# Kernel optimization log

Hardware: AMD Instinct MI355X
Metric: run time of the kernel (lower is better)

Reference implementation:

```python
"""Hybrid chunk-causal streaming encoder block (Hymba-style parallel head groups).

Each layer does the following:
  h = h + 1/2 * SwiGLU_a(RMSNorm(h))                     (macaron half-step FFN, before mixing)
  n = RMSNorm(h); z = n @ W_in                          (one combined projection, columns split by group)
  [GLA group | Retention group] -> concat -> @ W_out     (parallel head groups)
  h = h + mix
  h = h + 1/2 * SwiGLU_b(RMSNorm(h))                     (macaron half-step FFN, after mixing)
  h = h + sigmoid(RMSNorm(h) @ W_g) * (p[i] @ W_p)       (per-layer input embedding)
The stack ends with a final RMSNorm.

Both mixers are chunk-causal with CHUNK = 64. Inside a chunk every frame reads every frame,
using a symmetric decay over distance. Across chunks a forward recurrence over chunk states is used.

Inputs:  x (BATCH, SEQ, D_MODEL), p (DEPTH, BATCH, SEQ, PLE_DIM), per-layer weights stacked on DEPTH.
Output:  (BATCH, SEQ, D_MODEL)
"""
import jax, jax.numpy as jnp
from jax import lax
import numpy as np

D_MODEL = 1024
BATCH = 4
SEQ = 4096
DEPTH = 1

CHUNK = 64
PLE_DIM = 256
D_FF = 2816
MIX_WIDTH = D_MODEL
GLA_HEADS = 4
GLA_WIDTH = MIX_WIDTH // 2
GLA_DV = GLA_WIDTH // GLA_HEADS
GLA_DK = GLA_DV // 2
GLA_QK = GLA_HEADS * GLA_DK
GLA_GATE_RANK = 16
GLA_GATE_NORM = 16.0
RET_HEADS = 4
RET_WIDTH = MIX_WIDTH - GLA_WIDTH
RET_DV = RET_WIDTH // RET_HEADS
RET_DK = RET_DV // 2
RET_QK = RET_HEADS * RET_DK
ROPE_BASE = 10000.0
EPS = 1e-6
IN_COLS = 2 * GLA_QK + 2 * GLA_WIDTH + GLA_GATE_RANK + 2 * RET_QK + 2 * RET_WIDTH


def rms_norm(x, g):
    xf = x.astype(jnp.float32)
    y = xf * lax.rsqrt(jnp.mean(xf * xf, axis=-1, keepdims=True) + EPS)
    return (y * g.astype(jnp.float32)).astype(x.dtype)


def swiglu(x, w_gate, w_up, w_down):
    return (jax.nn.silu(x @ w_gate) * (x @ w_up)) @ w_down


def to_chunks(t, heads, dim):
    b, s, _ = t.shape
    return t.reshape(b, s // CHUNK, CHUNK, heads, dim).transpose(0, 3, 1, 2, 4)


def from_chunks(t):
    b, h, nc, c, d = t.shape
    return t.transpose(0, 2, 3, 1, 4).reshape(b, nc * c, h, d)


def chunk_state_scan(local_state, chunk_decay):
    """Exclusive forward recurrence over chunks: S_c = a_c * S_{c-1} + U_c.
    local_state (B,H,NC,dk,dv), chunk_decay (B,H,NC,dk,1); returns state entering each chunk."""
    def step(state, inp):
        u, a = inp
        return a * state + u, state
    xs = (jnp.moveaxis(local_state, 2, 0), jnp.moveaxis(chunk_decay, 2, 0))
    _, prev = lax.scan(step, jnp.zeros_like(local_state[:, :, 0]), xs)
    return jnp.moveaxis(prev, 0, 2)


def rope(t, heads, dim):
    b, s, _ = t.shape
    half = dim // 2
    inv = ROPE_BASE ** (-jnp.arange(half, dtype=jnp.float32) / half)
    ang = jnp.arange(s, dtype=jnp.float32)[:, None] * inv[None, :]
    cos = jnp.cos(ang)[None, :, None, :].astype(t.dtype)
    sin = jnp.sin(ang)[None, :, None, :].astype(t.dtype)
    th = t.reshape(b, s, heads, dim)
    t1, t2 = th[..., :half], th[..., half:]
    out = jnp.concatenate([t1 * cos - t2 * sin, t2 * cos + t1 * sin], axis=-1)
    return out.reshape(b, s, heads * dim)


def gla_mixer(q, k, v, r, gate_lr, w_gate_up, b_gate, g_norm):
    """Gated linear attention, chunk-causal. q,k (B,S,GLA_QK); v,r (B,S,GLA_WIDTH); gate_lr (B,S,RANK).
    weight(t,s) = prod_{u in (s,t]} alpha_u  for s <= t  (recurrence S_t = diag(alpha_t) S_{t-1} + k_t v_t^T)
    weight(t,s) = prod_{u in (t,s]} alpha_u  for s > t in the same chunk (symmetric in-chunk decay)."""
    dt = q.dtype
    b_, s_, _ = q.shape
    logit = gate_lr @ w_gate_up + b_gate
    log_a = jax.nn.log_sigmoid(logit.astype(jnp.float32)) / GLA_GATE_NORM
    cum = jnp.cumsum(to_chunks(log_a, GLA_HEADS, GLA_DK), axis=3)
    cum_last = cum[:, :, :, -1:, :]
    qc = to_chunks(q, GLA_HEADS, GLA_DK) * (GLA_DK ** -0.5)
    kc = to_chunks(k, GLA_HEADS, GLA_DK)
    vc = to_chunks(v, GLA_HEADS, GLA_DV)
    e_pos = jnp.exp(cum).astype(dt)
    e_neg = jnp.exp(-cum).astype(dt)
    q_fwd = qc * e_pos
    idx = jnp.arange(CHUNK)
    causal = idx[:, None] >= idx[None, :]
    s_fwd = jnp.einsum('bhnid,bhnjd->bhnij', q_fwd, kc * e_neg)
    s_bwd = jnp.einsum('bhnid,bhnjd->bhnij', qc * e_neg, kc * e_pos)
    scores = jnp.where(causal, s_fwd, s_bwd)
    o_intra = jnp.einsum('bhnij,bhnjv->bhniv', scores, vc)
    k_state = kc * jnp.exp(cum_last - cum).astype(dt)
    local = jnp.einsum('bhnjd,bhnjv->bhndv', k_state, vc)
    decay = jnp.exp(cum_last[:, :, :, 0, :])[..., None].astype(dt)
    prev = chunk_state_scan(local, decay)
    o_inter = jnp.einsum('bhnid,bhndv->bhniv', q_fwd, prev)
    o = rms_norm(from_chunks(o_intra + o_inter), g_norm.reshape(GLA_HEADS, GLA_DV))
    return o.reshape(b_, s_, GLA_WIDTH) * jax.nn.silu(r)


def retention_mixer(q, k, v, g, g_norm):
    """Multi-scale retention, chunkwise-recurrent form, chunk-causal with weight gamma_h^|t-s|.
    q,k (B,S,RET_QK); v,g (B,S,RET_WIDTH)."""
    dt = q.dtype
    b_, s_, _ = q.shape
    log_gamma = jnp.log(1.0 - 2.0 ** (-5.0 - jnp.arange(RET_HEADS, dtype=jnp.float32)))
    qc = to_chunks(rope(q, RET_HEADS, RET_DK), RET_HEADS, RET_DK) * (RET_DK ** -0.5)
    kc = to_chunks(rope(k, RET_HEADS, RET_DK), RET_HEADS, RET_DK)
    vc = to_chunks(v, RET_HEADS, RET_DV)
    pos = jnp.arange(CHUNK, dtype=jnp.float32)
    dist = jnp.abs(pos[:, None] - pos[None, :])
    dmask = jnp.exp(log_gamma[:, None, None] * dist)[None, :, None].astype(dt)
    scores = jnp.einsum('bhnid,bhnjd->bhnij', qc, kc) * dmask
    o_intra = jnp.einsum('bhnij,bhnjv->bhniv', scores, vc)
    k_dec = jnp.exp(log_gamma[:, None] * (CHUNK - 1 - pos)[None, :])[None, :, None, :, None].astype(dt)
    local = jnp.einsum('bhnjd,bhnjv->bhndv', kc * k_dec, vc)
    decay = jnp.broadcast_to(jnp.exp(log_gamma * CHUNK)[None, :, None, None, None].astype(dt),
                             local.shape[:-1] + (1,))
    prev = chunk_state_scan(local, decay)
    q_dec = jnp.exp(log_gamma[:, None] * (pos + 1.0)[None, :])[None, :, None, :, None].astype(dt)
    o_inter = jnp.einsum('bhnid,bhndv->bhniv', qc * q_dec, prev)
    o = rms_norm(from_chunks(o_intra + o_inter), g_norm.reshape(RET_HEADS, RET_DV))
    return o.reshape(b_, s_, RET_WIDTH) * jax.nn.silu(g)


def setup_inputs(seed: int = 0) -> dict:
    key = jax.random.key(seed)
    ks = jax.random.split(key, 21)
    f32 = jnp.float32

    def w(k, shape, fan_in):
        return jax.random.normal(k, shape, f32) * (fan_in ** -0.5)

    def gain(k, shape):
        return 1.0 + 0.02 * jax.random.normal(k, shape, f32)

    L = DEPTH
    return {
        "x": jax.random.normal(ks[0], (BATCH, SEQ, D_MODEL), f32),
        "p": jax.random.normal(ks[1], (DEPTH, BATCH, SEQ, PLE_DIM), f32),
        "g_ffn1": gain(ks[2], (L, D_MODEL)),
        "w_ffn1_gate": w(ks[3], (L, D_MODEL, D_FF), D_MODEL),
        "w_ffn1_up": w(ks[4], (L, D_MODEL, D_FF), D_MODEL),
        "w_ffn1_down": w(ks[5], (L, D_FF, D_MODEL), D_FF),
        "g_mix": gain(ks[6], (L, D_MODEL)),
        "w_in": w(ks[7], (L, D_MODEL, IN_COLS), D_MODEL),
        "w_gla_gate_up": w(ks[8], (L, GLA_GATE_RANK, GLA_QK), GLA_GATE_RANK),
        "b_gla_gate": 0.1 * jax.random.normal(ks[9], (L, GLA_QK), f32),
        "g_gla_out": gain(ks[10], (L, GLA_WIDTH)),
        "g_ret_out": gain(ks[11], (L, RET_WIDTH)),
        "w_out": w(ks[12], (L, MIX_WIDTH, D_MODEL), MIX_WIDTH),
        "g_ffn2": gain(ks[13], (L, D_MODEL)),
        "w_ffn2_gate": w(ks[14], (L, D_MODEL, D_FF), D_MODEL),
        "w_ffn2_up": w(ks[15], (L, D_MODEL, D_FF), D_MODEL),
        "w_ffn2_down": w(ks[16], (L, D_FF, D_MODEL), D_FF),
        "g_ple": gain(ks[17], (L, D_MODEL)),
        "w_ple_gate": w(ks[18], (L, D_MODEL, D_MODEL), D_MODEL),
        "w_ple_proj": w(ks[19], (L, PLE_DIM, D_MODEL), PLE_DIM),
        "g_final": gain(ks[20], (D_MODEL,)),
    }


def reference(x, p, g_ffn1, w_ffn1_gate, w_ffn1_up, w_ffn1_down, g_mix, w_in, w_gla_gate_up,
              b_gla_gate, g_gla_out, g_ret_out, w_out, g_ffn2, w_ffn2_gate, w_ffn2_up, w_ffn2_down,
              g_ple, w_ple_gate, w_ple_proj, g_final):
    sizes = [GLA_QK, GLA_QK, GLA_WIDTH, GLA_WIDTH, GLA_GATE_RANK, RET_QK, RET_QK, RET_WIDTH, RET_WIDTH]
    offsets = [int(o) for o in np.cumsum(sizes)[:-1]]
    h = x
    for i in range(DEPTH):
        h = h + 0.5 * swiglu(rms_norm(h, g_ffn1[i]), w_ffn1_gate[i], w_ffn1_up[i], w_ffn1_down[i])
        z = rms_norm(h, g_mix[i]) @ w_in[i]
        gq, gk, gv, gr, glr, rq, rk, rv, rg = jnp.split(z, offsets, axis=-1)
        y_gla = gla_mixer(gq, gk, gv, gr, glr, w_gla_gate_up[i], b_gla_gate[i], g_gla_out[i])
        y_ret = retention_mixer(rq, rk, rv, rg, g_ret_out[i])
        h = h + jnp.concatenate([y_gla, y_ret], axis=-1) @ w_out[i]
        h = h + 0.5 * swiglu(rms_norm(h, g_ffn2[i]), w_ffn2_gate[i], w_ffn2_up[i], w_ffn2_down[i])
        gate = jax.nn.sigmoid(rms_norm(h, g_ple[i]) @ w_ple_gate[i])
        h = h + gate * (p[i] @ w_ple_proj[i])
    return rms_norm(h, g_final)
```

## Files before the change

kernel.hip:

```cpp
#include <hip/hip_runtime.h>
#include <cstdio>
#include <cstdint>
namespace pg8 {
#define PG8_LAS __attribute__((address_space(3)))
typedef unsigned short bf16_t;
typedef short bf16x8 __attribute__((ext_vector_type(8)));
typedef float f32x4 __attribute__((ext_vector_type(4)));
typedef float f32x2 __attribute__((ext_vector_type(2)));
typedef unsigned u32x4 __attribute__((ext_vector_type(4)));
typedef unsigned u32x2 __attribute__((ext_vector_type(2)));
constexpr int BM = 256, BK = 64, HALF = 128, HTB = HALF * BK * 2  , STAGE_BYTES = 8 * HTB, NXCD = 8, WGM = 8;

__host__ __device__ __forceinline__ int lds_byte(int r, int c) { const int st = (r >> 4) * 2 + (c >> 5), rr = r & 15, cc = c & 31, ob = rr * 64 + cc * 2; return st * 1024 + (ob ^ (((ob >> 9) & 1) << 5)); }
__host__ __device__ __forceinline__ void stage_rc(int b, int& R, int& C) { const int st = b / 1024, sb = b % 1024, swz = sb ^ (((sb >> 9) & 1) << 5); R = (st >> 1) * 16 + swz / 64; C = (st & 1) * 32 + (swz % 64) / 2; }
__host__ __device__ __forceinline__ int perm32(int rho) { const int n = rho >> 4, i = rho & 15; return 8 * (i >> 2) + 4 * n + (i & 3); }

struct Unit { int pm, pn; };
struct Gemm { const bf16_t* A; const bf16_t* Bt; int M, N, K; };

struct StaticOrder {
    int nM, nN, nwg, G, c;
    __host__ __device__ void init(int M, int N, int G_, int c_) { nM = M / BM; nN = N / BM; nwg = nM * nN; G = G_; c = c_; }
    __host__ __device__ bool next(int i, Unit& u) const {
        const long L = (long)i * G + c; if (L >= nwg) return false;
// ... 384 lines not shown
            for (int bq = 0; bq < 2; ++bq)
#pragma unroll
                for (int r = 0; r < 16; ++r) acc[a][bq][r] = 0.f;
#pragma unroll
        for (int kj = 0; kj < 4; ++kj) { const int rb = 16 * kj + 8 * h;
            const bf16x8 a0 = tr_frag(Vt, 128, rb, rb + 4, 0, lane), a1 = tr_frag(Vt, 128, rb, rb + 4, 32, lane);
            const bf16x8 b0 = tr_frag(Kt, 128, rb, rb + 4, 0, lane), b1 = tr_frag(Kt, 128, rb, rb + 4, 32, lane);
            acc[0][0] = MFMA32(a0, b0, acc[0][0]); acc[0][1] = MFMA32(a0, b1, acc[0][1]); acc[1][0] = MFMA32(a1, b0, acc[1][0]); acc[1][1] = MFMA32(a1, b1, acc[1][1]); }
#pragma unroll
        for (int cvl = 0; cvl < 2; ++cvl)
#pragma unroll
            for (int cd = 0; cd < 2; ++cd)
#pragma unroll
                for (int r = 0; r < 16; r += 2) {
                    bf16_t* p0 = st + (size_t)(vh * 64 + 32 * cvl + crow(r, h)) * 64 + 32 * cd + c; const unsigned w = pk2(acc[cvl][cd][r], acc[cvl][cd][r + 1]);
                    p0[0] = (bf16_t)(w & 0xffffu); p0[64] = (bf16_t)(w >> 16); }
    }
}

#define MIX_FENCE() asm volatile("" ::: "memory")
template <int KIND> __device__ __forceinline__ void m3_unit(const MixPtrs& P, int u, ldsp lds, int lane) {
    asm volatile("" : "+v"(lane));
    const int c = lane & 31, h = lane >> 5;
    const int n = u & 63, hd = (u >> 6) & 3, b = u >> 8, row0 = b * SEQ + n * 64, gh = KIND * 16 + b * 4 + hd;
    const bf16_t* zq = P.Z + (size_t)row0 * ZP + (KIND == 0 ? ZC_GQ : ZC_RQ) + hd * 64;
    const bf16_t* zk = P.Z + (size_t)row0 * ZP + (KIND == 0 ? ZC_GK : ZC_RK) + hd * 64;
    const bf16_t* zv = P.Z + (size_t)row0 * ZP + (KIND == 0 ? ZC_GV : ZC_RV) + hd * 128;
    const bf16_t* zr = P.Z + (size_t)row0 * ZP + (KIND == 0 ? ZC_GR : ZC_RG) + hd * 128;
    const bf16_t* pt = P.ST + ((size_t)gh * NCH + n) * 8192;
    const float* gn = (KIND == 0 ? P.g_gla : P.g_ret) + hd * 128;
    const float* cum = P.CUM + (size_t)u * 4096 + lane * 32;
    const float lg = ret_log_gamma(hd);
    tile_to_lds<128>(zv, lds, lane);
#pragma unroll 1
    for (int ti = 0; ti < 2; ++ti) {
        const int i = 32 * ti + c;
        bf16x8 qf[4];
        const bf16_t* qrow = zq + (size_t)i * ZP;
#pragma unroll
        for (int ks = 0; ks < 4; ++ks) { u32x2 lo, hi; ld_dfrag(qrow, ks, h, lo, hi);
            if (KIND == 0) { const float* cp = cum + ti * 2048 + ks * 8; const f32x4 c0 = *(const f32x4*)cp, c1 = *(const f32x4*)(cp + 4);
                float fp[8];
#pragma unroll
                for (int e = 0; e < 4; ++e) { fp[e] = __expf(c0[e]); fp[4 + e] = __expf(c1[e]); }
                qf[ks] = scale8(lo, hi, fp);
            } else { qf[ks] = mk8(lo, hi); } }
        MIX_FENCE();
        bf16x8 spk[2][2];
#pragma unroll
        for (int tj = 0; tj < 2; ++tj) {
            f32x16 T;
            const bf16_t* krow = zk + (size_t)(32 * tj + c) * ZP;
            if (KIND == 0) {
                const bool need_f = (tj <= ti), need_b = (tj >= ti);
                f32x16 F, Bw;
#pragma unroll
                for (int r = 0; r < 16; ++r) { F[r] = 0.f; Bw[r] = 0.f; }
                if (need_f) {
#pragma unroll
                    for (int ks = 0; ks < 4; ++ks) { u32x2 lo, hi; ld_dfrag(krow, ks, h, lo, hi);
                        const float* cp = cum + tj * 2048 + ks * 8; const f32x4 c0 = *(const f32x4*)cp, c1 = *(const f32x4*)(cp + 4);
                        float fn[8];
#pragma unroll
                        for (int e = 0; e < 4; ++e) { fn[e] = __expf(-c0[e]); fn[4 + e] = __expf(-c1[e]); }
                        F = MFMA32(scale8(lo, hi, fn), qf[ks], F); if (ks & 1) MIX_FENCE(); } }
                if (need_b) {
#pragma unroll
                    for (int ks = 0; ks < 4; ++ks) { u32x2 lo, hi, ql, qh; ld_dfrag(krow, ks, h, lo, hi); ld_dfrag(qrow, ks, h, ql, qh);
                        const float* cp = cum + tj * 2048 + ks * 8; const f32x4 c0 = *(const f32x4*)cp, c1 = *(const f32x4*)(cp + 4);
                        const float* cq = cum + ti * 2048 + ks * 8; const f32x4 q0 = *(const f32x4*)cq, q1 = *(const f32x4*)(cq + 4);
                        float fp[8], fn[8];
#pragma unroll
                        for (int e = 0; e < 4; ++e) { fp[e] = __expf(c0[e]); fp[4 + e] = __expf(c1[e]); fn[e] = __expf(-q0[e]); fn[4 + e] = __expf(-q1[e]); }
                        Bw = MFMA32(scale8(lo, hi, fp), scale8(ql, qh, fn), Bw); MIX_FENCE(); } }
#pragma unroll
                for (int r = 0; r < 16; ++r) { const int j = 32 * tj + crow(r, h); T[r] = need_f ? ((need_b && i < j) ? Bw[r] : F[r]) : Bw[r]; }
            } else {
#pragma unroll
                for (int r = 0; r < 16; ++r) T[r] = 0.f;
#pragma unroll
                for (int ks = 0; ks < 4; ++ks) { u32x2 lo, hi; ld_dfrag(krow, ks, h, lo, hi); T = MFMA32(mk8(lo, hi), qf[ks], T); }
#pragma unroll
                for (int r = 0; r < 16; ++r) { const int j = 32 * tj + crow(r, h); const int dist = i >= j ? i - j : j - i; T[r] *= __expf(lg * (float)dist); }
            }
            spk[tj][0] = pack_step(T, 0); spk[tj][1] = pack_step(T, 1);
            MIX_FENCE();
        }
        f32x16 acc[4];
#pragma unroll
        for (int cv = 0; cv < 4; ++cv) {
#pragma unroll
            for (int r = 0; r < 16; ++r) acc[cv][r] = 0.f;
#pragma unroll
            for (int ks = 0; ks < 4; ++ks) { u32x2 lo, hi; ld_dfrag(pt + (size_t)(32 * cv + c) * 64, ks, h, lo, hi); acc[cv] = MFMA32(mk8(lo, hi), qf[ks], acc[cv]); }
            MIX_FENCE();
        }
        if (KIND == 1) { const float qd = __expf(lg * (float)(i + 1));
#pragma unroll
            for (int cv = 0; cv < 4; ++cv)
#pragma unroll
                for (int r = 0; r < 16; ++r) acc[cv][r] *= qd; }
#pragma unroll
        for (int cv = 0; cv < 4; ++cv) {
#pragma unroll
            for (int tj = 0; tj < 2; ++tj)
#pragma unroll
                for (int s = 0; s < 2; ++s) { const int rb = 32 * tj + 16 * s + 4 * h; acc[cv] = MFMA32(tr_frag(lds, 256, rb, rb + 8, 32 * cv, lane), spk[tj][s], acc[cv]); }
            MIX_FENCE();
        }
        float ss = 0.f;
#pragma unroll
        for (int cv = 0; cv < 4; ++cv)
#pragma unroll
            for (int r = 0; r < 16; ++r) ss += acc[cv][r] * acc[cv][r];
        ss += __shfl_xor(ss, 32);
        const float rs = 1.0f / sqrtf(ss * (1.0f / 128.0f) + pg8::RMS_EPS);
        bf16_t* yrow = P.Y + (size_t)(row0 + i) * 1024 + KIND * 512 + hd * 128;
        const bf16_t* rrow = zr + (size_t)i * ZP;
#pragma unroll
        for (int cv = 0; cv < 4; ++cv) {
#pragma unroll
            for (int g = 0; g < 4; ++g) { const int v0 = 32 * cv + 8 * g + 4 * h; const f32x4 gv = *(const f32x4*)(gn + v0); const u32x2 rw = *(const u32x2*)(rrow + v0);
                u32x2 w; w.x = pk2(acc[cv][4 * g] * rs * gv[0] * lo16(rw.x), acc[cv][4 * g + 1] * rs * gv[1] * hi16(rw.x));
                w.y = pk2(acc[cv][4 * g + 2] * rs * gv[2] * lo16(rw.y), acc[cv][4 * g + 3] * rs * gv[3] * hi16(rw.y));
                *(u32x2*)(yrow + v0) = w; }
            MIX_FENCE();
        }
    }
}

__device__ __forceinline__ void m2_scan(const MixPtrs& P, int T, int NT) {
    for (int pi = T; pi < 32 * 4096; pi += NT) {
        const int gh = pi >> 12, e = (pi & 4095) * 2, d = e & 63, hd = gh & 3;
        bf16_t* p = P.ST + (size_t)gh * NCH * 8192 + e;
        const bool isg = gh < 16;
        const float ar = __expf(ret_log_gamma(hd) * 64.0f);
        const float* dp = P.DEC + (size_t)(gh & 15) * NCH * 64 + d;
        float s0 = 0.f, s1 = 0.f;
#pragma unroll 8
        for (int n = 0; n < NCH; ++n) {
            const unsigned w = *(const unsigned*)(p + (size_t)n * 8192);
            float a0 = ar, a1 = ar;
            if (isg) { const f32x2 a = *(const f32x2*)(dp + n * 64); a0 = a[0]; a1 = a[1]; }
            *(unsigned*)(p + (size_t)n * 8192) = pk2(s0, s1);
            s0 = a0 * s0 + lo16(w); s1 = a1 * s1 + hi16(w);
        }
    }
}
}

#ifndef PHMASK
#define PHMASK 0xFFFF
#endif
constexpr int NWAVES = 8;
constexpr int BATCH = 4, SEQ = 4096, D = 1024, FF = 2816, PLE = 256, NZ = 3328  , IN_COLS = 3088;
constexpr int M = BATCH * SEQ;
constexpr size_t MiB = 1u << 20;
constexpr size_t WS_CTL = 0, CTL_ZERO_BYTES = 64 * 1024;
constexpr size_t WS_PARTA = 1 * MiB, WS_PARTB = 2 * MiB;
constexpr size_t WS_GLR = 3 * MiB;
constexpr size_t WS_COS = 4 * MiB, WS_SIN = 4 * MiB + 512 * 1024;
constexpr size_t WS_DEC = 5 * MiB;
constexpr size_t WS_W1 = 6 * MiB;
constexpr size_t WS_WD1 = 17 * MiB;
constexpr size_t WS_CUM = 6 * MiB;
constexpr size_t WS_WIN = 23 * MiB;
constexpr size_t WS_WOUT = 30 * MiB;
constexpr size_t WS_W2 = 32 * MiB;
constexpr size_t WS_WD2 = 43 * MiB;
constexpr size_t WS_WPG = 49 * MiB;
constexpr size_t WS_WPP = 51 * MiB;
constexpr size_t WS_PB = 52 * MiB;
constexpr size_t WS_HB = 60 * MiB;
constexpr size_t WS_BIG = 92 * MiB;
constexpr size_t WS_ST = 188 * MiB;
constexpr size_t WS_Y = 220 * MiB;
constexpr size_t WS_END = 252 * MiB;
static_assert(WS_WD1 + (size_t)D * FF * 2 <= WS_WIN && WS_CUM + 16 * MiB <= WS_WIN && WS_WIN + (size_t)NZ * D * 2 <= WS_WOUT && WS_WD2 + (size_t)D * FF * 2 <= WS_WPG, "weights map");
static_assert(WS_END <= 256 * MiB, "d_ws map");
constexpr int CW_BAR = 1024;
constexpr int RING_OFF = 0, RING_BYTES = 131072;
constexpr int LDSCTL_OFF = RING_BYTES, MISC_OFF = LDSCTL_OFF + 320;
constexpr int LDS_BYTES = 147456;
static_assert(MISC_OFF + 128 <= LDS_BYTES, "LDS map");

#define GAS __attribute__((address_space(1)))
#define LAS __attribute__((address_space(3)))
typedef unsigned short bf16;
typedef unsigned v4u __attribute__((ext_vector_type(4)));
typedef float f32x4 __attribute__((ext_vector_type(4)));
typedef GAS unsigned gu32;
#define RLX_AGENT __ATOMIC_RELAXED, __HIP_MEMORY_SCOPE_AGENT
#define LDS_WAIT() asm volatile("s_waitcnt lgkmcnt(0)" ::: "memory")
#define VM_WAIT() asm volatile("s_waitcnt vmcnt(0)" ::: "memory")
__device__ __forceinline__ unsigned pk2(float lo, float hi) { return pg8::cvt_pk_bf16(lo, hi); }

#define XB_TMO      128
#define XB_XCNT(j)  (256  + 64 * (j))
#define XB_XSUB(j)  (1280 + 64 * (j))
#define XB_XGEN(j)  (2304 + 64 * (j))
#define XB_TOP      3328
#define XB_TOPGEN   3392
#define XCD_BAR_WORDS 3456
#define XB_SPIN_CAP (1u << 18)
static_assert((CW_BAR + XCD_BAR_WORDS) * 4 <= (int)CTL_ZERO_BYTES, "barrier words inside the memset region");
__device__ __forceinline__ unsigned xb_ld(unsigned* p)              { return __hip_atomic_load(p, __ATOMIC_RELAXED, __HIP_MEMORY_SCOPE_AGENT); }
__device__ __forceinline__ unsigned xb_add(unsigned* p, unsigned v) { return __hip_atomic_fetch_add(p, v, __ATOMIC_RELAXED, __HIP_MEMORY_SCOPE_AGENT); }
__device__ __forceinline__ unsigned xb_xcc_id() { return (unsigned)__builtin_amdgcn_s_getreg((3 << 11) | 20) & 0xFu; }
#define XB_SPIN(cond, bar) do { unsigned _sp = 0; while (cond) { __builtin_amdgcn_s_sleep(1); \
    if ((++_sp & 255u) == 0u) { if (xb_ld(&(bar)[XB_TMO])) break; if (_sp > XB_SPIN_CAP) { atomicAdd(&(bar)[XB_TMO], 1u); break; } } } } while (0)
struct XcdBarrier { unsigned* bar; unsigned x; volatile LAS unsigned* st; int wave; };
__device__ __forceinline__ bool xb_thread0(int wave) { return wave == 0 && __builtin_amdgcn_mbcnt_hi(~0u, __builtin_amdgcn_mbcnt_lo(~0u, 0u)) == 0u; }
__device__ __forceinline__ XcdBarrier xcd_barrier_post(unsigned* bar, volatile LAS unsigned* st, int wave) {
    XcdBarrier b; b.bar = bar; b.x = xb_xcc_id(); b.st = st; b.wave = wave;
    if (xb_thread0(wave)) (void)xb_add(&bar[XB_XCNT(b.x)], 1u);
    return b;
}
__device__ __forceinline__ void xcd_barrier_complete(unsigned* bar, unsigned x, unsigned& nloc, unsigned& nx) {
    const unsigned G = gridDim.x * gridDim.y * gridDim.z;
    unsigned sum, cnt, mine, sp = 0u;
    for (;;) {
        sum = 0u; cnt = 0u; mine = 0u;
#pragma unroll
        for (unsigned j = 0; j < 16; ++j) { const unsigned c = xb_ld(&bar[XB_XCNT(j)]); sum += c; cnt += (c > 0u) ? 1u : 0u; mine = (j == x) ? c : mine; }
        if (sum == G) break;
        __builtin_amdgcn_s_sleep(1);
        if ((++sp & 255u) == 0u) { if (xb_ld(&bar[XB_TMO])) break; if (sp > XB_SPIN_CAP) { atomicAdd(&bar[XB_TMO], 1u); break; } }
    }
    nloc = mine > 0u ? mine : 1u; nx = cnt > 0u ? cnt : 1u;
}
__device__ __forceinline__ void xcd_barrier(const XcdBarrier& b) {
    asm volatile("s_waitcnt vmcnt(0)" ::: "memory");
    __syncthreads();
    if (xb_thread0(b.wave)) {
        unsigned* bar = b.bar;
        __builtin_amdgcn_s_waitcnt(0);
        unsigned nloc = b.st[0], nx = b.st[1];
        if (nloc == 0u) { xcd_barrier_complete(bar, b.x, nloc, nx); b.st[0] = nloc; b.st[1] = nx; }
        const unsigned old = xb_add(&bar[XB_XSUB(b.x)], 1u);
        const unsigned gen = old / nloc;
        if (old + 1u == (gen + 1u) * nloc) {
            __builtin_amdgcn_fence(__ATOMIC_RELEASE, "agent");
            asm volatile("s_waitcnt vmcnt(0)" ::: "memory");
            const unsigned og = xb_add(&bar[XB_TOP], 1u);
            const unsigned tg = og / nx;
            if (og + 1u == (tg + 1u) * nx) xb_add(&bar[XB_TOPGEN], 1u);
            else XB_SPIN(xb_ld(&bar[XB_TOPGEN]) == tg, bar);
            __builtin_amdgcn_fence(__ATOMIC_ACQUIRE, "agent");
            xb_add(&bar[XB_XGEN(b.x)], 1u);
            asm volatile("s_waitcnt vmcnt(0)" ::: "memory");
        } else {
            XB_SPIN(xb_ld(&bar[XB_XGEN(b.x)]) == gen, bar);
            __builtin_amdgcn_fence(__ATOMIC_ACQUIRE, "agent");
            asm volatile("s_waitcnt vmcnt(0)" ::: "memory");
        }
    }
    __syncthreads();
}

__device__ __forceinline__ float wave_sum(float v) {
#pragma unroll
    for (int o = 1; o < 64; o <<= 1) v += __shfl_xor(v, o);
    return v;
}
__device__ __forceinline__ void p0_item(const float* W, int K, int N, const float* gain, bf16* WT, int k0, int c0, int nvalid, int dst0, LAS float* scr, int lane) {
#pragma unroll 8
    for (int i = 0; i < 32; ++i) { const int kk = 2 * i + (lane >> 5), cc = lane & 31;
        float v = 0.f; if (cc < nvalid) { v = W[(size_t)(k0 + kk) * N + c0 + cc]; if (gain) v *= gain[k0 + kk]; }
        scr[kk * 33 + cc] = v; }
    LDS_WAIT(); asm volatile("" ::: "memory");
    const int c = lane & 7;
#pragma unroll
    for (int j = 0; j < 4; ++j) { const int n = (lane >> 3) + 8 * j; const LAS float* s = scr + (8 * c) * 33 + n;
        v4u o; o.x = pk2(s[0 * 33], s[1 * 33]); o.y = pk2(s[2 * 33], s[3 * 33]); o.z = pk2(s[4 * 33], s[5 * 33]); o.w = pk2(s[6 * 33], s[7 * 33]);
        *(GAS v4u*)(WT + (size_t)(dst0 + n) * K + k0 + 8 * c) = o; }
    LDS_WAIT(); asm volatile("" ::: "memory");
}
__device__ __forceinline__ void win_group(int dst0, int& c0, int& nvalid) {
    nvalid = 32;
    if (dst0 < 1536) { c0 = dst0; return; }
    if (dst0 < 2048) {
        const int seg = (dst0 - 1536) >> 8, p = (dst0 - 1536) & 255, bj = p >> 7, hd = (p >> 5) & 3;
        c0 = 1552 + seg * 256 + hd * 64 + bj * 32; return; }
    if (dst0 < 3072) { c0 = dst0 + 16; return; }
    if (dst0 == 3072) { c0 = 1536; nvalid = 16; return; }
    c0 = 0; nvalid = 0;
}

struct KArgs { const float* in[21]; float* out; unsigned char* ws; };

__global__ void __launch_bounds__(NWAVES * 64, 2) hymba_fwd(KArgs args) {
    extern __shared__ __attribute__((aligned(16))) unsigned char lds_raw[];
    LAS unsigned char* lds = (LAS unsigned char*)lds_raw;
    volatile LAS unsigned* MISC = (volatile LAS unsigned*)(lds + MISC_OFF);
    const int wave = __builtin_amdgcn_readfirstlane((int)threadIdx.x >> 6);
#define PHASE_TID() int lane = (int)__builtin_amdgcn_mbcnt_hi(~0u, __builtin_amdgcn_mbcnt_lo(~0u, 0u)); asm volatile("" : "+v"(lane)); const int tid = wave * 64 + lane; (void)tid
    const int G = gridDim.x; const int bx = blockIdx.x; const int vcu = (G % 8 == 0) ? (bx % 8) * (G / 8) + bx / 8 : bx;
    unsigned char* ws = args.ws;
    const float* x = args.in[0]; const float* pin = args.in[1]; const float* g_ffn1 = args.in[2]; const float* w1g = args.in[3]; const float* w1u = args.in[4]; const float* w1d = args.in[5];
    const float* g_mix = args.in[6]; const float* w_in = args.in[7]; const float* wgu = args.in[8]; const float* bgate = args.in[9]; const float* g_gla = args.in[10]; const float* g_ret = args.in[11];
    const float* w_out = args.in[12]; const float* g_ffn2 = args.in[13]; const float* w2g = args.in[14]; const float* w2u = args.in[15]; const float* w2d = args.in[16];
    const float* g_ple = args.in[17]; const float* w_pg = args.in[18]; const float* w_pp = args.in[19]; const float* g_final = args.in[20];
    float* out = args.out;
    gu32* ctl = (gu32*)(ws + WS_CTL);
    float* PARTA = (float*)(ws + WS_PARTA); float* PARTB = (float*)(ws + WS_PARTB); float* GLR = (float*)(ws + WS_GLR);
    float* COS = (float*)(ws + WS_COS); float* SIN = (float*)(ws + WS_SIN); float* DEC = (float*)(ws + WS_DEC); float* CUM = (float*)(ws + WS_CUM);
    bf16* W1T = (bf16*)(ws + WS_W1); bf16* WD1T = (bf16*)(ws + WS_WD1); bf16* WINT = (bf16*)(ws + WS_WIN); bf16* WOUTT = (bf16*)(ws + WS_WOUT);
    bf16* W2T = (bf16*)(ws + WS_W2); bf16* WD2T = (bf16*)(ws + WS_WD2); bf16* WPGT = (bf16*)(ws + WS_WPG); bf16* WPPT = (bf16*)(ws + WS_WPP);
    bf16* PB = (bf16*)(ws + WS_PB); bf16* HB = (bf16*)(ws + WS_HB); bf16* BIG = (bf16*)(ws + WS_BIG); bf16* ST = (bf16*)(ws + WS_ST); bf16* Y = (bf16*)(ws + WS_Y);

    for (int u = threadIdx.x; u < (LDS_BYTES - LDSCTL_OFF) / 4; u += NWAVES * 64) ((LAS unsigned*)(lds + LDSCTL_OFF))[u] = 0u;
    __syncthreads();
    XcdBarrier bar = xcd_barrier_post((unsigned*)(ctl + CW_BAR), MISC + 8, wave);
#define GRID_BAR() xcd_barrier(bar)
    const int gw = vcu * NWAVES + wave, NGW = G * NWAVES;

    if (PHMASK & 1) {
        PHASE_TID();
        LAS float* scr = (LAS float*)(lds + RING_OFF + wave * 16384);
        constexpr int I_GU = (D / 64) * (FF / 32), I_DN = (FF / 64) * (D / 32), I_IN = (D / 64) * (NZ / 32), I_SQ = (D / 64) * (D / 32), I_PP = (PLE / 64) * (D / 32);
        constexpr int NITEMS = 4 * I_GU + 2 * I_DN + I_IN + 2 * I_SQ + I_PP;
        for (int it = gw; it < NITEMS; it += NGW) {
            int r = it;
            if (r < 4 * I_GU) {
                const int which = r / I_GU; r -= which * I_GU; const int kb = r / (FF / 32), nb = r % (FF / 32), j0 = nb * 32;
                const float* W = which == 0 ? w1g : which == 1 ? w1u : which == 2 ? w2g : w2u; const float* gain = which < 2 ? g_ffn1 : g_ffn2; bf16* WT = which < 2 ? W1T : W2T;
                p0_item(W, D, FF, gain, WT, kb * 64, j0, 32, 256 * (j0 >> 7) + 128 * (which & 1) + (j0 & 127), scr, lane); continue; }
            r -= 4 * I_GU;
            if (r < 2 * I_DN) { const int which = r / I_DN; r -= which * I_DN; const int kb = r / (D / 32), nb = r % (D / 32);
                p0_item(which == 0 ? w1d : w2d, FF, D, nullptr, which == 0 ? WD1T : WD2T, kb * 64, nb * 32, 32, nb * 32, scr, lane); continue; }
            r -= 2 * I_DN;
            if (r < I_IN) { const int kb = r / (NZ / 32), nb = r % (NZ / 32); int c0, nv; win_group(nb * 32, c0, nv);
                p0_item(w_in, D, IN_COLS, g_mix, WINT, kb * 64, c0, nv, nb * 32, scr, lane); continue; }
            r -= I_IN;
            if (r < 2 * I_SQ) { const int which = r / I_SQ; r -= which * I_SQ; const int kb = r / (D / 32), nb = r % (D / 32);
                p0_item(which == 0 ? w_out : w_pg, D, D, which == 0 ? nullptr : g_ple, which == 0 ? WOUTT : WPGT, kb * 64, nb * 32, 32, nb * 32, scr, lane); continue; }
            r -= 2 * I_SQ;
            { const int kb = r / (D / 32), nb = r % (D / 32); p0_item(w_pp, PLE, D, nullptr, WPPT, kb * 64, nb * 32, 32, nb * 32, scr, lane); }
        }
        for (int m = gw; m < M; m += NGW) {
            const GAS f32x4* xr = (const GAS f32x4*)(x + (size_t)m * D) + lane; f32x4 v[4]; float s = 0.f;
#pragma unroll
            for (int j = 0; j < 4; ++j) { v[j] = xr[64 * j]; s += (v[j].x * v[j].x + v[j].y * v[j].y) + (v[j].z * v[j].z + v[j].w * v[j].w); }
            s = wave_sum(s);
            GAS unsigned long long* o8 = (GAS unsigned long long*)(HB + (size_t)m * D) + lane;
#pragma unroll
            for (int j = 0; j < 4; ++j) o8[64 * j] = (unsigned long long)pk2(v[j].x, v[j].y) | ((unsigned long long)pk2(v[j].z, v[j].w) << 32);
            if (lane < 16) PARTA[(size_t)m * 16 + lane] = lane == 0 ? s : 0.f;
        }
        for (int m = gw; m < M; m += NGW) { const f32x4 v = *((const GAS f32x4*)(pin + (size_t)m * PLE) + lane);
            *((GAS unsigned long long*)(PB + (size_t)m * PLE) + lane) = (unsigned long long)pk2(v.x, v.y) | ((unsigned long long)pk2(v.z, v.w) << 32); }
        for (int e = bx * (NWAVES * 64) + tid; e < SEQ * 32; e += G * NWAVES * 64) { const int pos = e >> 5, i = e & 31;
            const float inv = powf(10000.0f, -(float)i / 32.0f); const float ang = (float)pos * inv; COS[e] = cosf(ang); SIN[e] = sinf(ang); }
    }
    GRID_BAR();

    if (PHMASK & 2) { pg8::Gemm g{HB, W1T, M, 2 * FF, D}; pg8::StaticOrder S; S.init(M, 2 * FF, G, bx);
      pg8::EpiSwiGLU E{BIG, FF, PARTA};
      pg8::gemm_phase<pg8::EpiSwiGLU, pg8::StaticOrder, true, true>(lds + RING_OFF, g, S, E, wave); }
    GRID_BAR();
    if (PHMASK & 4) { pg8::Gemm g{BIG, WD1T, M, D, FF}; pg8::StaticOrder S; S.init(M, D, G, bx);
      pg8::EpiResid E{x, out, HB, PARTB, 0.5f, D};
      pg8::gemm_phase<pg8::EpiResid, pg8::StaticOrder, true, true>(lds + RING_OFF, g, S, E, wave); }
    GRID_BAR();
    if (PHMASK & 8) { pg8::Gemm g{HB, WINT, M, NZ, D}; pg8::StaticOrder S; S.init(M, NZ, G, bx);
      pg8::EpiZ E{BIG, GLR, PARTB, COS, SIN};
      pg8::gemm_phase<pg8::EpiZ, pg8::StaticOrder, true, true>(lds + RING_OFF, g, S, E, wave); }
    GRID_BAR();
    const mix::MixPtrs MP{BIG, GLR, ST, DEC, CUM, Y, wgu, bgate, g_gla, g_ret};
    if (PHMASK & 16) {
        PHASE_TID();
        const mix::ldsp wl = lds + RING_OFF + wave * 16384;
        const int kind = wave >> 2;
        for (int u = vcu * 4 + (wave & 3); u < 1024; u += G * 4) { if (kind == 0) mix::m1_unit<0>(MP, u, wl, lane); else mix::m1_unit<1>(MP, u, wl, lane); }
    }
    GRID_BAR();
    if (PHMASK & 32) { PHASE_TID(); mix::m2_scan(MP, bx * (NWAVES * 64) + tid, G * NWAVES * 64); }
    GRID_BAR();
    if (PHMASK & 64) {
        PHASE_TID();
        const mix::ldsp wl = lds + RING_OFF + wave * 16384;
        const int kind = wave >> 2;
        for (int u = vcu * 4 + (wave & 3); u < 1024; u += G * 4) { if (kind == 0) mix::m3_unit<0>(MP, u, wl, lane); else mix::m3_unit<1>(MP, u, wl, lane); }
    }
    GRID_BAR();
    if (PHMASK & 128) { pg8::Gemm g{Y, WOUTT, M, D, D}; pg8::StaticOrder S; S.init(M, D, G, bx);
      pg8::EpiResid E{out, out, HB, PARTA, 1.0f, D};
      pg8::gemm_phase<pg8::EpiResid, pg8::StaticOrder, true, true>(lds + RING_OFF, g, S, E, wave); }
    GRID_BAR();
    if (PHMASK & 256) { pg8::Gemm g{HB, W2T, M, 2 * FF, D}; pg8::StaticOrder S; S.init(M, 2 * FF, G, bx);
      pg8::EpiSwiGLU E{BIG, FF, PARTA};
      pg8::gemm_phase<pg8::EpiSwiGLU, pg8::StaticOrder, true, true>(lds + RING_OFF, g, S, E, wave); }
    GRID_BAR();
    if (PHMASK & 512) { pg8::Gemm g{BIG, WD2T, M, D, FF}; pg8::StaticOrder S; S.init(M, D, G, bx);
      pg8::EpiResid E{out, out, HB, PARTB, 0.5f, D};
      pg8::gemm_phase<pg8::EpiResid, pg8::StaticOrder, true, true>(lds + RING_OFF, g, S, E, wave); }
    if (PHMASK & 1024) { pg8::Gemm g{PB, WPPT, M, D, PLE}; pg8::StaticOrder S; S.init(M, D, G, bx);
      pg8::EpiPlainBf16 E{ST, D};
      pg8::gemm_phase<pg8::EpiPlainBf16, pg8::StaticOrder, true, true>(lds + RING_OFF, g, S, E, wave); }
    GRID_BAR();
    if (PHMASK & 2048) { pg8::Gemm g{HB, WPGT, M, D, D}; pg8::StaticOrder S; S.init(M, D, G, bx);
      pg8::EpiPle E{out, out, ST, PARTB, PARTA, D};
      pg8::gemm_phase<pg8::EpiPle, pg8::StaticOrder, true, true>(lds + RING_OFF, g, S, E, wave); }
    GRID_BAR();
    if (PHMASK & 4096) {
        PHASE_TID();
        const bool bad = xb_ld((unsigned*)(ctl + CW_BAR) + XB_TMO) != 0u; const float qn = __builtin_nanf("");
        for (int m = gw; m < M; m += NGW) {
            const float rs = pg8::rstd_from_part(PARTA, m);
            GAS f32x4* orow = (GAS f32x4*)(out + (size_t)m * D) + lane; const GAS f32x4* gf = (const GAS f32x4*)g_final + lane;
#pragma unroll
            for (int j = 0; j < 4; ++j) { f32x4 v = orow[64 * j] * rs * gf[64 * j]; if (bad) v = (f32x4){qn, qn, qn, qn}; orow[64 * j] = v; }
        }
    }
}

extern "C" void kernel_launch(void* const* d_in, const int* in_sizes, int n_in, void* d_out, int out_size, void* d_ws, size_t ws_size, hipStream_t stream) {
    static int grid = 0;
    if (grid == 0) {
        if (n_in != 21 || in_sizes[0] != M * D || out_size != M * D || ws_size < WS_END) { fprintf(stderr, "kernel_launch: unexpected shapes (n_in %d, in0 %d, out %d, ws %zu); nothing launched\n", n_in, n_in > 0 ? in_sizes[0] : -1, out_size, ws_size); grid = -1; return; }
        int dev = 0, cus = 0, per_cu = 0;
        if (hipGetDevice(&dev) != hipSuccess || hipDeviceGetAttribute(&cus, hipDeviceAttributeMultiprocessorCount, dev) != hipSuccess) { fprintf(stderr, "kernel_launch: device query failed\n"); grid = -1; return; }
        if (hipFuncSetAttribute((const void*)hymba_fwd, hipFuncAttributeMaxDynamicSharedMemorySize, LDS_BYTES) != hipSuccess) { fprintf(stderr, "kernel_launch: hipFuncSetAttribute failed\n"); grid = -1; return; }
        if (hipOccupancyMaxActiveBlocksPerMultiprocessor(&per_cu, (const void*)hymba_fwd, NWAVES * 64, LDS_BYTES) != hipSuccess || per_cu < 1) { fprintf(stderr, "kernel_launch: occupancy query says %d blocks per CU\n", per_cu); per_cu = 1; }
        (void)hipGetLastError();
        grid = cus;
    }
    if (grid < 0) return;
    if (hipMemsetAsync((char*)d_ws + WS_CTL, 0, CTL_ZERO_BYTES, stream) != hipSuccess) { fprintf(stderr, "kernel_launch: memset failed\n"); return; }
    KArgs a{};
    for (int i = 0; i < 21; ++i) a.in[i] = (const float*)d_in[i];
    a.out = (float*)d_out; a.ws = (unsigned char*)d_ws;
    hipLaunchKernelGGL(hymba_fwd, dim3(grid), dim3(NWAVES * 64), LDS_BYTES, stream, a);
    const hipError_t le = hipPeekAtLastError();
    if (le != hipSuccess) fprintf(stderr, "kernel_launch: launch failed: %s\n", hipGetErrorName(le));
}
```

Baseline: 1.084 ms.

## Shrink in-projection GEMM to 3072 columns and compute gate low-rank via MFMA side pass

The in-projection GEMM no longer pads its N dimension to 3328 columns. It now covers exactly 3072, and the 16-column GLA gate low-rank slice is produced by a separate small MFMA loop that writes GLR directly, with a split-K reduction through LDS. The weight pre-transpose now loads four floats at a time, and the input-cast loops process several rows per wave. A DUPMASK debug macro is also added that can repeat phases; it is off by default. The aim is to drop roughly a 256-wide tile column of wasted GEMM work, at the cost of an extra pass over HB and extra block syncs.

```diff
diff --git a/kernel.hip b/kernel.hip
--- a/kernel.hip
+++ b/kernel.hip
@@ -560,8 +560,13 @@
 #ifndef PHMASK
 #define PHMASK 0xFFFF
 #endif
+#ifndef DUPMASK
+#define DUPMASK 0
+#endif
+#define REPS(bit) for (int rep_ = 0; rep_ < ((DUPMASK & (bit)) ? 2 : 1); ++rep_)
+#define REP_BAR(bit) if ((DUPMASK & (bit)) && rep_ == 1) GRID_BAR()
 constexpr int NWAVES = 8;
-constexpr int BATCH = 4, SEQ = 4096, D = 1024, FF = 2816, PLE = 256, NZ = 3328  , IN_COLS = 3088;
+constexpr int BATCH = 4, SEQ = 4096, D = 1024, FF = 2816, PLE = 256, NZ = 3072  , NZG = 3104  , IN_COLS = 3088;
 constexpr int M = BATCH * SEQ;
 constexpr size_t MiB = 1u << 20;
 constexpr size_t WS_CTL = 0, CTL_ZERO_BYTES = 64 * 1024;
@@ -584,7 +589,7 @@
 constexpr size_t WS_ST = 188 * MiB;
 constexpr size_t WS_Y = 220 * MiB;
 constexpr size_t WS_END = 252 * MiB;
-static_assert(WS_WD1 + (size_t)D * FF * 2 <= WS_WIN && WS_CUM + 16 * MiB <= WS_WIN && WS_WIN + (size_t)NZ * D * 2 <= WS_WOUT && WS_WD2 + (size_t)D * FF * 2 <= WS_WPG, "weights map");
+static_assert(WS_WD1 + (size_t)D * FF * 2 <= WS_WIN && WS_CUM + 16 * MiB <= WS_WIN && WS_WIN + (size_t)NZG * D * 2 <= WS_WOUT && WS_WD2 + (size_t)D * FF * 2 <= WS_WPG, "weights map");
 static_assert(WS_END <= 256 * MiB, "d_ws map");
 constexpr int CW_BAR = 1024;
 constexpr int RING_OFF = 0, RING_BYTES = 131072;
@@ -672,10 +677,13 @@
     return v;
 }
 __device__ __forceinline__ void p0_item(const float* W, int K, int N, const float* gain, bf16* WT, int k0, int c0, int nvalid, int dst0, LAS float* scr, int lane) {
-#pragma unroll 8
-    for (int i = 0; i < 32; ++i) { const int kk = 2 * i + (lane >> 5), cc = lane & 31;
-        float v = 0.f; if (cc < nvalid) { v = W[(size_t)(k0 + kk) * N + c0 + cc]; if (gain) v *= gain[k0 + kk]; }
-        scr[kk * 33 + cc] = v; }
+    const int r8 = lane >> 3, cc = (lane & 7) * 4;
+    f32x4 v[8]; float gn[8];
+    const float* wp = W + (size_t)(k0 + r8) * N + c0 + cc;
+#pragma unroll
+    for (int i = 0; i < 8; ++i) { v[i] = (cc < nvalid) ? *(const f32x4*)(wp + (size_t)(8 * i) * N) : (f32x4){0.f, 0.f, 0.f, 0.f}; gn[i] = gain ? gain[k0 + 8 * i + r8] : 1.0f; }
+#pragma unroll
+    for (int i = 0; i < 8; ++i) { LAS float* d = scr + (8 * i + r8) * 33 + cc; d[0] = v[i].x * gn[i]; d[1] = v[i].y * gn[i]; d[2] = v[i].z * gn[i]; d[3] = v[i].w * gn[i]; }
     LDS_WAIT(); asm volatile("" ::: "memory");
     const int c = lane & 7;
 #pragma unroll
@@ -723,10 +731,10 @@
 #define GRID_BAR() xcd_barrier(bar)
     const int gw = vcu * NWAVES + wave, NGW = G * NWAVES;
 
-    if (PHMASK & 1) {
+    REPS(1) if (PHMASK & 1) { REP_BAR(1);
         PHASE_TID();
         LAS float* scr = (LAS float*)(lds + RING_OFF + wave * 16384);
-        constexpr int I_GU = (D / 64) * (FF / 32), I_DN = (FF / 64) * (D / 32), I_IN = (D / 64) * (NZ / 32), I_SQ = (D / 64) * (D / 32), I_PP = (PLE / 64) * (D / 32);
+        constexpr int I_GU = (D / 64) * (FF / 32), I_DN = (FF / 64) * (D / 32), I_IN = (D / 64) * (NZG / 32), I_SQ = (D / 64) * (D / 32), I_PP = (PLE / 64) * (D / 32);
         constexpr int NITEMS = 4 * I_GU + 2 * I_DN + I_IN + 2 * I_SQ + I_PP;
         for (int it = gw; it < NITEMS; it += NGW) {
             int r = it;
@@ -738,7 +746,7 @@
             if (r < 2 * I_DN) { const int which = r / I_DN; r -= which * I_DN; const int kb = r / (D / 32), nb = r % (D / 32);
                 p0_item(which == 0 ? w1d : w2d, FF, D, nullptr, which == 0 ? WD1T : WD2T, kb * 64, nb * 32, 32, nb * 32, scr, lane); continue; }
             r -= 2 * I_DN;
-            if (r < I_IN) { const int kb = r / (NZ / 32), nb = r % (NZ / 32); int c0, nv; win_group(nb * 32, c0, nv);
+            if (r < I_IN) { const int kb = r / (NZG / 32), nb = r % (NZG / 32); int c0, nv; win_group(nb * 32, c0, nv);
                 p0_item(w_in, D, IN_COLS, g_mix, WINT, kb * 64, c0, nv, nb * 32, scr, lane); continue; }
             r -= I_IN;
             if (r < 2 * I_SQ) { const int which = r / I_SQ; r -= which * I_SQ; const int kb = r / (D / 32), nb = r % (D / 32);
@@ -746,37 +754,62 @@
             r -= 2 * I_SQ;
             { const int kb = r / (D / 32), nb = r % (D / 32); p0_item(w_pp, PLE, D, nullptr, WPPT, kb * 64, nb * 32, 32, nb * 32, scr, lane); }
         }
-        for (int m = gw; m < M; m += NGW) {
-            const GAS f32x4* xr = (const GAS f32x4*)(x + (size_t)m * D) + lane; f32x4 v[4]; float s = 0.f;
-#pragma unroll
-            for (int j = 0; j < 4; ++j) { v[j] = xr[64 * j]; s += (v[j].x * v[j].x + v[j].y * v[j].y) + (v[j].z * v[j].z + v[j].w * v[j].w); }
-            s = wave_sum(s);
-            GAS unsigned long long* o8 = (GAS unsigned long long*)(HB + (size_t)m * D) + lane;
-#pragma unroll
-            for (int j = 0; j < 4; ++j) o8[64 * j] = (unsigned long long)pk2(v[j].x, v[j].y) | ((unsigned long long)pk2(v[j].z, v[j].w) << 32);
-            if (lane < 16) PARTA[(size_t)m * 16 + lane] = lane == 0 ? s : 0.f;
-        }
-        for (int m = gw; m < M; m += NGW) { const f32x4 v = *((const GAS f32x4*)(pin + (size_t)m * PLE) + lane);
-            *((GAS unsigned long long*)(PB + (size_t)m * PLE) + lane) = (unsigned long long)pk2(v.x, v.y) | ((unsigned long long)pk2(v.z, v.w) << 32); }
+        for (int m = gw * 2; m < M; m += NGW * 2) {
+            f32x4 v[2][4]; float s[2];
+#pragma unroll
+            for (int q = 0; q < 2; ++q) { const GAS f32x4* xr = (const GAS f32x4*)(x + (size_t)(m + q) * D) + lane;
+#pragma unroll
+                for (int j = 0; j < 4; ++j) v[q][j] = xr[64 * j]; }
+#pragma unroll
+            for (int q = 0; q < 2; ++q) { float a = 0.f;
+#pragma unroll
+                for (int j = 0; j < 4; ++j) a += (v[q][j].x * v[q][j].x + v[q][j].y * v[q][j].y) + (v[q][j].z * v[q][j].z + v[q][j].w * v[q][j].w);
+                s[q] = wave_sum(a);
+                GAS unsigned long long* o8 = (GAS unsigned long long*)(HB + (size_t)(m + q) * D) + lane;
+#pragma unroll
+                for (int j = 0; j < 4; ++j) o8[64 * j] = (unsigned long long)pk2(v[q][j].x, v[q][j].y) | ((unsigned long long)pk2(v[q][j].z, v[q][j].w) << 32);
+                if (lane < 16) PARTA[(size_t)(m + q) * 16 + lane] = lane == 0 ? s[q] : 0.f; }
+        }
+        for (int m = gw * 4; m < M; m += NGW * 4) { f32x4 v[4];
+#pragma unroll
+            for (int q = 0; q < 4; ++q) v[q] = *((const GAS f32x4*)(pin + (size_t)(m + q) * PLE) + lane);
+#pragma unroll
+            for (int q = 0; q < 4; ++q) *((GAS unsigned long long*)(PB + (size_t)(m + q) * PLE) + lane) = (unsigned long long)pk2(v[q].x, v[q].y) | ((unsigned long long)pk2(v[q].z, v[q].w) << 32); }
         for (int e = bx * (NWAVES * 64) + tid; e < SEQ * 32; e += G * NWAVES * 64) { const int pos = e >> 5, i = e & 31;
             const float inv = powf(10000.0f, -(float)i / 32.0f); const float ang = (float)pos * inv; COS[e] = cosf(ang); SIN[e] = sinf(ang); }
     }
     GRID_BAR();
 
-    if (PHMASK & 2) { pg8::Gemm g{HB, W1T, M, 2 * FF, D}; pg8::StaticOrder S; S.init(M, 2 * FF, G, bx);
+    REPS(2) if (PHMASK & 2) { REP_BAR(2); pg8::Gemm g{HB, W1T, M, 2 * FF, D}; pg8::StaticOrder S; S.init(M, 2 * FF, G, bx);
       pg8::EpiSwiGLU E{BIG, FF, PARTA};
       pg8::gemm_phase<pg8::EpiSwiGLU, pg8::StaticOrder, true, true>(lds + RING_OFF, g, S, E, wave); }
     GRID_BAR();
-    if (PHMASK & 4) { pg8::Gemm g{BIG, WD1T, M, D, FF}; pg8::StaticOrder S; S.init(M, D, G, bx);
+    REPS(4) if (PHMASK & 4) { REP_BAR(4); pg8::Gemm g{BIG, WD1T, M, D, FF}; pg8::StaticOrder S; S.init(M, D, G, bx);
       pg8::EpiResid E{x, out, HB, PARTB, 0.5f, D};
       pg8::gemm_phase<pg8::EpiResid, pg8::StaticOrder, true, true>(lds + RING_OFF, g, S, E, wave); }
     GRID_BAR();
-    if (PHMASK & 8) { pg8::Gemm g{HB, WINT, M, NZ, D}; pg8::StaticOrder S; S.init(M, NZ, G, bx);
+    REPS(8) if (PHMASK & 8) { REP_BAR(8); pg8::Gemm g{HB, WINT, M, NZ, D}; pg8::StaticOrder S; S.init(M, NZ, G, bx);
       pg8::EpiZ E{BIG, GLR, PARTB, COS, SIN};
-      pg8::gemm_phase<pg8::EpiZ, pg8::StaticOrder, true, true>(lds + RING_OFF, g, S, E, wave); }
+      pg8::gemm_phase<pg8::EpiZ, pg8::StaticOrder, true, true>(lds + RING_OFF, g, S, E, wave);
+      { PHASE_TID();
+        typedef short bf16x8_t __attribute__((ext_vector_type(8)));
+        const int kh = wave >> 2, fr = lane & 15, fq = lane >> 4;
+        LAS f32x4* red = (LAS f32x4*)(lds + RING_OFF) + (wave & 3) * 64 + lane;
+        for (int t0 = vcu * 4; t0 < M / 16; t0 += G * 4) { const int t = t0 + (wave & 3);
+            const bf16* ap = HB + (size_t)(t * 16 + fr) * D + kh * 512 + 8 * fq; const bf16* bp = WINT + (size_t)(3072 + fr) * D + kh * 512 + 8 * fq;
+            f32x4 acc = {0.f, 0.f, 0.f, 0.f};
+#pragma unroll
+            for (int ks = 0; ks < 16; ++ks) { const bf16x8_t a = *(const bf16x8_t*)(ap + 32 * ks), b = *(const bf16x8_t*)(bp + 32 * ks); acc = __builtin_amdgcn_mfma_f32_16x16x32_bf16(a, b, acc, 0, 0, 0); }
+            if (kh == 1) *red = acc;
+            LDS_WAIT(); __syncthreads();
+            if (kh == 0) { const f32x4 o = *red;
+#pragma unroll
+                for (int r = 0; r < 4; ++r) { const int row = t * 16 + 4 * fq + r; GLR[(size_t)row * 16 + fr] = (acc[r] + o[r]) * pg8::rstd_from_part(PARTB, row); } }
+            __syncthreads();
+        } } }
     GRID_BAR();
     const mix::MixPtrs MP{BIG, GLR, ST, DEC, CUM, Y, wgu, bgate, g_gla, g_ret};
-    if (PHMASK & 16) {
+    REPS(16) if (PHMASK & 16) { REP_BAR(16);
         PHASE_TID();
         const mix::ldsp wl = lds + RING_OFF + wave * 16384;
         const int kind = wave >> 2;
@@ -785,7 +818,7 @@
     GRID_BAR();
     if (PHMASK & 32) { PHASE_TID(); mix::m2_scan(MP, bx * (NWAVES * 64) + tid, G * NWAVES * 64); }
     GRID_BAR();
-    if (PHMASK & 64) {
+    REPS(64) if (PHMASK & 64) { REP_BAR(64);
         PHASE_TID();
         const mix::ldsp wl = lds + RING_OFF + wave * 16384;
         const int kind = wave >> 2;
@@ -796,7 +829,7 @@
       pg8::EpiResid E{out, out, HB, PARTA, 1.0f, D};
       pg8::gemm_phase<pg8::EpiResid, pg8::StaticOrder, true, true>(lds + RING_OFF, g, S, E, wave); }
     GRID_BAR();
-    if (PHMASK & 256) { pg8::Gemm g{HB, W2T, M, 2 * FF, D}; pg8::StaticOrder S; S.init(M, 2 * FF, G, bx);
+    REPS(256) if (PHMASK & 256) { REP_BAR(256); pg8::Gemm g{HB, W2T, M, 2 * FF, D}; pg8::StaticOrder S; S.init(M, 2 * FF, G, bx);
       pg8::EpiSwiGLU E{BIG, FF, PARTA};
       pg8::gemm_phase<pg8::EpiSwiGLU, pg8::StaticOrder, true, true>(lds + RING_OFF, g, S, E, wave); }
     GRID_BAR();
```

Result: faster. 1.044 ms (-3.7%).
